# Kernel tuning notes

Hardware: AMD Instinct MI355X
Metric: run time of the kernel (lower is better)

The kernel has to match this reference:

```python
import jax
import jax.numpy as jnp
from jax import lax

D_MODEL = 1024
BATCH = 2
SEQ = 16384
DEPTH = 2

GRID_W = 64
CTX_LEN = 256
Q_BLOCK = 128
WINDOW = 128
ROPE_BASE = 10000.0
EPS = 1e-6
NEG_INF = -1e30

MLA_HEADS = 8
MLA_NOPE = 64
MLA_ROPE = 32
MLA_V = 64
MLA_Q_RANK = 256
MLA_KV_RANK = 256

GQA_HEADS = 8
GQA_KV_HEADS = 2
GQA_DIM = 64

WIN_HEADS = 8
WIN_KV_HEADS = 2
WIN_DIM = 64

CONV_CH = 512
CONV_K = 3

AB_MIX = MLA_HEADS * MLA_V + GQA_HEADS * GQA_DIM
AB_SPLIT = (MLA_Q_RANK, MLA_KV_RANK, MLA_ROPE,
            GQA_HEADS * GQA_DIM, GQA_KV_HEADS * GQA_DIM, GQA_KV_HEADS * GQA_DIM,
            AB_MIX)
AB_IN = sum(AB_SPLIT)
CD_MIX = WIN_HEADS * WIN_DIM + CONV_CH
CD_SPLIT = (WIN_HEADS * WIN_DIM, WIN_KV_HEADS * WIN_DIM, WIN_KV_HEADS * WIN_DIM,
            CONV_CH, CONV_CH, CONV_CH, CD_MIX)
CD_IN = sum(CD_SPLIT)


def rmsnorm(x, gain=None):
    xf = x.astype(jnp.float32)
    y = xf * lax.rsqrt(jnp.mean(xf * xf, axis=-1, keepdims=True) + EPS)
    if gain is not None:
        y = y * gain.astype(jnp.float32)
    return y.astype(x.dtype)


def adaln(x, mod):
    shift, scale, gate = jnp.split(mod, 3, axis=-1)
    return rmsnorm(x) * (1.0 + scale) + shift, gate


def split_cols(t, sizes):
    out, off = [], 0
    for n in sizes:
        out.append(t[..., off:off + n])
        off += n
    return out


def grid_positions(n):
    rows = n // GRID_W
    row = jnp.repeat(jnp.arange(rows, dtype=jnp.float32), GRID_W)
    col = jnp.tile(jnp.arange(GRID_W, dtype=jnp.float32), rows)
    return row, col


def rope_1d(x, pos):
    half = x.shape[-1] // 2
    inv = ROPE_BASE ** (-jnp.arange(half, dtype=jnp.float32) / half)
    ang = pos[:, None] * inv[None, :]
    cos = jnp.cos(ang)[:, None, :].astype(x.dtype)
    sin = jnp.sin(ang)[:, None, :].astype(x.dtype)
    x1, x2 = x[..., :half], x[..., half:]
    return jnp.concatenate([x1 * cos - x2 * sin, x2 * cos + x1 * sin], axis=-1)


def axial_rope(x, row, col):
    half = x.shape[-1] // 2
    return jnp.concatenate([rope_1d(x[..., :half], row), rope_1d(x[..., half:], col)], axis=-1)


def rope_tail(x, rot_dim, row, col):
    return jnp.concatenate([x[..., :-rot_dim], axial_rope(x[..., -rot_dim:], row, col)], axis=-1)


def ctx_attention(q, k, v, sink=None):
    b, l, h, d = q.shape
    hk = k.shape[2]
    g = h // hk
    qg = q.reshape(b, l, hk, g, d)
    s = jnp.einsum('bqkgd,bnkd->bkgqn', qg, k, preferred_element_type=jnp.float32) * (d ** -0.5)
    if sink is not None:
        sk = jnp.broadcast_to(sink.reshape(hk, g).astype(jnp.float32)[None, :, :, None, None], (b, hk, g, l, 1))
        p = jax.nn.softmax(jnp.concatenate([s, sk], axis=-1), axis=-1)[..., :l]
    else:
        p = jax.nn.softmax(s, axis=-1)
    o = jnp.einsum('bkgqn,bnkd->bqkgd', p.astype(v.dtype), v)
    return o.reshape(b, l, h, v.shape[-1])


def joint_dense_attention(q, k, v, kc, vc):
    b, s, h, d = q.shape
    hk = k.shape[2]
    g = h // hk
    nb = s // Q_BLOCK
    kk = jnp.concatenate([kc, k], axis=1)
    vv = jnp.concatenate([vc, v], axis=1)
    qb = jnp.moveaxis(q.reshape(b, nb, Q_BLOCK, hk, g, d), 1, 0)

    def block(qi):
        sc = jnp.einsum('bqkgd,bnkd->bkgqn', qi, kk, preferred_element_type=jnp.float32) * (d ** -0.5)
        p = jax.nn.softmax(sc, axis=-1)
        return jnp.einsum('bkgqn,bnkd->bqkgd', p.astype(vv.dtype), vv)

    o = lax.map(block, qb)
    return jnp.moveaxis(o, 0, 1).reshape(b, s, h, v.shape[-1])


def joint_window_attention(q, k, v, kc, vc, sink):
    b, s, h, d = q.shape
    hk = k.shape[2]
    g = h // hk
    nb = s // Q_BLOCK
    l = kc.shape[1]
    pad = ((0, 0), (Q_BLOCK, Q_BLOCK), (0, 0), (0, 0))
    kp, vp = jnp.pad(k, pad), jnp.pad(v, pad)

    def bands(t):
        return jnp.concatenate(
            [t[:, j * Q_BLOCK: j * Q_BLOCK + s].reshape(b, nb, Q_BLOCK, hk, t.shape[-1]) for j in range(3)], axis=2)

    kb = jnp.moveaxis(bands(kp), 1, 0)
    vb = jnp.moveaxis(bands(vp), 1, 0)
    qb = jnp.moveaxis(q.reshape(b, nb, Q_BLOCK, hk, g, d), 1, 0)
    blk = jnp.arange(nb)[:, None, None] * Q_BLOCK
    qpos = blk + jnp.arange(Q_BLOCK)[None, :, None]
    kpos = blk - Q_BLOCK + jnp.arange(3 * Q_BLOCK)[None, None, :]
    mask = (jnp.abs(qpos - kpos) <= WINDOW) & (kpos >= 0) & (kpos < s)
    sink_l = sink.reshape(hk, g).astype(jnp.float32)
    scale = d ** -0.5

    def block(args):
        qi, ki, vi, mi = args
        s_loc = jnp.einsum('bqkgd,bmkd->bkgqm', qi, ki, preferred_element_type=jnp.float32) * scale
        s_loc = jnp.where(mi[None, None, None], s_loc, NEG_INF)
        s_ctx = jnp.einsum('bqkgd,blkd->bkgql', qi, kc, preferred_element_type=jnp.float32) * scale
        s_snk = jnp.broadcast_to(sink_l[None, :, :, None, None], (b, hk, g, Q_BLOCK, 1))
        p = jax.nn.softmax(jnp.concatenate([s_ctx, s_loc, s_snk], axis=-1), axis=-1)
        return (jnp.einsum('bkgql,blkd->bqkgd', p[..., :l].astype(vc.dtype), vc)
                + jnp.einsum('bkgqm,bmkd->bqkgd', p[..., l:l + 3 * Q_BLOCK].astype(vi.dtype), vi))

    o = lax.map(block, (qb, kb, vb, mask))
    return jnp.moveaxis(o, 0, 1).reshape(b, s, h, v.shape[-1])


def short_conv(u, w):
    ch = u.shape[-1]
    return lax.conv_general_dilated(u, w[:, None, :].astype(u.dtype), window_strides=(1,),
                                    padding=((CONV_K // 2, CONV_K // 2),),
                                    dimension_numbers=('NWC', 'WIO', 'NWC'), feature_group_count=ch)


def heads_ab(pp, cq_gain, ckv_gain, w_uq, w_ukv, q_gain, k_gain, qg_gain, kg_gain):
    cq, ckv, kr, gq, gk, gv, gate = split_cols(pp, AB_SPLIT)
    lead = pp.shape[:-1]
    qa = (rmsnorm(cq, cq_gain) @ w_uq).reshape(lead + (MLA_HEADS, MLA_NOPE + MLA_ROPE))
    kv = (rmsnorm(ckv, ckv_gain) @ w_ukv).reshape(lead + (MLA_HEADS, MLA_NOPE + MLA_V))
    kr_h = jnp.broadcast_to(kr[..., None, :], lead + (MLA_HEADS, MLA_ROPE))
    ka = jnp.concatenate([kv[..., :MLA_NOPE], kr_h], axis=-1)
    va = kv[..., MLA_NOPE:]
    qb = rmsnorm(gq.reshape(lead + (GQA_HEADS, GQA_DIM)), qg_gain)
    kb = rmsnorm(gk.reshape(lead + (GQA_KV_HEADS, GQA_DIM)), kg_gain)
    vb = gv.reshape(lead + (GQA_KV_HEADS, GQA_DIM))
    return rmsnorm(qa, q_gain), rmsnorm(ka, k_gain), va, qb, kb, vb, gate


def ab_layer(x, xc, mod, mod_c, w_in, w_out, cq_gain, ckv_gain, w_uq, w_ukv, q_gain, k_gain,
             qg_gain, kg_gain, row, col, update_ctx):
    b, s, _ = x.shape
    h, gate = adaln(x, mod)
    hc, gate_c = adaln(xc, mod_c)
    wts = (cq_gain, ckv_gain, w_uq, w_ukv, q_gain, k_gain, qg_gain, kg_gain)
    qa, ka, va, qb, kb, vb, g = heads_ab(h @ w_in, *wts)
    qac, kac, vac, qbc, kbc, vbc, gc = heads_ab(hc @ w_in, *wts)
    qa, ka = rope_tail(qa, MLA_ROPE, row, col), rope_tail(ka, MLA_ROPE, row, col)
    qb, kb = axial_rope(qb, row, col), axial_rope(kb, row, col)
    oa = joint_dense_attention(qa, ka, va, kac, vac).reshape(b, s, -1)
    ob = joint_dense_attention(qb, kb, vb, kbc, vbc).reshape(b, s, -1)
    mix = jnp.concatenate([oa, ob], axis=-1) * jax.nn.silu(g)
    x = x + gate * (mix @ w_out)
    if update_ctx:
        l = xc.shape[1]
        oac = ctx_attention(qac, kac, vac).reshape(b, l, -1)
        obc = ctx_attention(qbc, kbc, vbc).reshape(b, l, -1)
        mixc = jnp.concatenate([oac, obc], axis=-1) * jax.nn.silu(gc)
        xc = xc + gate_c * (mixc @ w_out)
    return x, xc


def heads_cd(pp, q_gain, k_gain):
    pq, pk, pv, gb, gcc, gh, gate = split_cols(pp, CD_SPLIT)
    lead = pp.shape[:-1]
    q = rmsnorm(pq.reshape(lead + (WIN_HEADS, WIN_DIM)), q_gain)
    k = rmsnorm(pk.reshape(lead + (WIN_KV_HEADS, WIN_DIM)), k_gain)
    v = pv.reshape(lead + (WIN_KV_HEADS, WIN_DIM))
    return q, k, v, gb, gcc, gh, gate


def cd_layer(x, xc, mod, mod_c, w_in, w_out, q_gain, k_gain, sink, conv_w, row, col, update_ctx):
    b, s, _ = x.shape
    h, gate = adaln(x, mod)
    hc, gate_c = adaln(xc, mod_c)
    q, k, v, gb, gcv, gh, g = heads_cd(h @ w_in, q_gain, k_gain)
    qc, kc, vc, gbc, gcvc, ghc, gc = heads_cd(hc @ w_in, q_gain, k_gain)
    q, k = axial_rope(q, row, col), axial_rope(k, row, col)
    oc = joint_window_attention(q, k, v, kc, vc, sink).reshape(b, s, -1)
    od = gb * short_conv(gcv * gh, conv_w)
    mix = jnp.concatenate([oc, od], axis=-1) * jax.nn.silu(g)
    x = x + gate * (mix @ w_out)
    if update_ctx:
        l = xc.shape[1]
        occ = ctx_attention(qc, kc, vc, sink).reshape(b, l, -1)
        odc = gbc * short_conv(gcvc * ghc, conv_w)
        mixc = jnp.concatenate([occ, odc], axis=-1) * jax.nn.silu(gc)
        xc = xc + gate_c * (mixc @ w_out)
    return x, xc


def setup_inputs(seed: int = 0) -> dict:
    key = jax.random.key(seed)
    ks = iter(jax.random.split(key, 32))
    f32 = jnp.float32
    n_ab = (DEPTH + 1) // 2
    n_cd = DEPTH // 2

    def nrm(shape, scale):
        return jax.random.normal(next(ks), shape, f32) * scale

    def gain(shape):
        return 1.0 + 0.1 * jax.random.normal(next(ks), shape, f32)

    return {
        'x': nrm((BATCH, SEQ, D_MODEL), 1.0),
        'c': nrm((BATCH, D_MODEL), 1.0),
        'ctx': nrm((BATCH, CTX_LEN, D_MODEL), 1.0),
        'c_ctx': nrm((D_MODEL,), 1.0),
        'mod_w': nrm((DEPTH, D_MODEL, 3 * D_MODEL), D_MODEL ** -0.5),
        'mod_b': nrm((DEPTH, 3 * D_MODEL), 0.02),
        'ab_w_in': nrm((n_ab, D_MODEL, AB_IN), D_MODEL ** -0.5),
        'ab_w_out': nrm((n_ab, AB_MIX, D_MODEL), AB_MIX ** -0.5),
        'mla_cq_gain': gain((n_ab, MLA_Q_RANK)),
        'mla_ckv_gain': gain((n_ab, MLA_KV_RANK)),
        'mla_w_uq': nrm((n_ab, MLA_Q_RANK, MLA_HEADS * (MLA_NOPE + MLA_ROPE)), MLA_Q_RANK ** -0.5),
        'mla_w_ukv': nrm((n_ab, MLA_KV_RANK, MLA_HEADS * (MLA_NOPE + MLA_V)), MLA_KV_RANK ** -0.5),
        'mla_q_gain': gain((n_ab, MLA_NOPE + MLA_ROPE)),
        'mla_k_gain': gain((n_ab, MLA_NOPE + MLA_ROPE)),
        'gqa_q_gain': gain((n_ab, GQA_DIM)),
        'gqa_k_gain': gain((n_ab, GQA_DIM)),
        'cd_w_in': nrm((n_cd, D_MODEL, CD_IN), D_MODEL ** -0.5),
        'cd_w_out': nrm((n_cd, CD_MIX, D_MODEL), CD_MIX ** -0.5),
        'win_q_gain': gain((n_cd, WIN_DIM)),
        'win_k_gain': gain((n_cd, WIN_DIM)),
        'win_sink': nrm((n_cd, WIN_HEADS), 0.5),
        'conv_w': nrm((n_cd, CONV_K, CONV_CH), CONV_K ** -0.5),
    }


def reference(x, c, ctx, c_ctx, mod_w, mod_b, ab_w_in, ab_w_out, mla_cq_gain, mla_ckv_gain,
              mla_w_uq, mla_w_ukv, mla_q_gain, mla_k_gain, gqa_q_gain, gqa_k_gain,
              cd_w_in, cd_w_out, win_q_gain, win_k_gain, win_sink, conv_w):
    n = x.shape[1]
    row, col = grid_positions(n)
    sc = jax.nn.silu(c)
    scc = jax.nn.silu(c_ctx)
    xc = ctx
# ... rest of the reference not shown
```

## Files before the change

### kernel.hip

```cpp
#include <hip/hip_runtime.h>
#include <hip/hip_cooperative_groups.h>
#include <cstdio>
#include <cstdint>
namespace cg = cooperative_groups;

typedef unsigned short u16;
using bf16x8 = __attribute__((ext_vector_type(8))) short;
using s16x4  = __attribute__((ext_vector_type(4))) short;
using f32x16 = __attribute__((ext_vector_type(16))) float;
using u32x4  = __attribute__((ext_vector_type(4))) unsigned;
using u32x2  = __attribute__((ext_vector_type(2))) unsigned;

constexpr int NB = 2, SEQ = 16384, DM = 1024, CL = 256;
constexpr int NLAT = NB * SEQ;
constexpr int NROW = NLAT + NB * CL;
constexpr int KVLEN = CL + SEQ;
constexpr int KV2LEN = KVLEN + 128;
constexpr int LD_AB = 2432, LD_CD = 3328;
constexpr float EPS = 1e-6f;
constexpr float QS_A = 0.14724461f;
constexpr float QS_B = 0.18033688f;
constexpr float LOG2E = 1.4426950408889634f;

constexpr size_t OFF_MODV      = 0;
constexpr size_t OFF_WT_IN_AB  = 73728;
constexpr size_t OFF_WT_OUT_AB = OFF_WT_IN_AB + (size_t)LD_AB * 1024 * 2;
constexpr size_t OFF_WT_UQ     = OFF_WT_OUT_AB + (size_t)1024 * 1024 * 2;
constexpr size_t OFF_WT_UKV    = OFF_WT_UQ + (size_t)768 * 256 * 2;
constexpr size_t OFF_WT_IN_CD  = OFF_WT_UKV + (size_t)1024 * 256 * 2;
constexpr size_t OFF_WT_OUT_CD = OFF_WT_IN_CD + (size_t)3328 * 1024 * 2;
constexpr size_t OFF_XC1       = OFF_WT_OUT_CD + (size_t)1024 * 1024 * 2;
constexpr size_t OFF_H         = OFF_XC1 + (size_t)512 * 1024 * 4;
constexpr size_t OFF_PP        = OFF_H + (size_t)NROW * 1024 * 2;
constexpr size_t OFF_QA        = OFF_PP + (size_t)NROW * 3328 * 2;
constexpr size_t OFF_QCA       = OFF_QA + (size_t)NB * 8 * SEQ * 96 * 2;
constexpr size_t OFF_KA        = OFF_QCA + (size_t)NB * 8 * CL * 96 * 2;
constexpr size_t OFF_VA        = OFF_KA + (size_t)NB * 8 * KVLEN * 96 * 2;
constexpr size_t OFF_QB        = OFF_VA + (size_t)NB * 8 * KVLEN * 64 * 2;
constexpr size_t OFF_QCB       = OFF_QB + (size_t)NB * 8 * SEQ * 64 * 2;
constexpr size_t OFF_KB        = OFF_QCB + (size_t)NB * 8 * CL * 64 * 2;
constexpr size_t OFF_VB        = OFF_KB + (size_t)NB * 2 * KVLEN * 64 * 2;
constexpr size_t OFF_END       = OFF_VB + (size_t)NB * 2 * KVLEN * 64 * 2;
constexpr size_t OFF_Q2        = OFF_QA;
constexpr size_t OFF_K2        = OFF_Q2 + (size_t)NB * 8 * SEQ * 64 * 2;
constexpr size_t OFF_V2        = OFF_K2 + (size_t)NB * 2 * KV2LEN * 64 * 2;
constexpr size_t OFF_X1B       = OFF_QA + ((size_t)64 << 20);
static_assert(OFF_V2 + (size_t)NB * 2 * KV2LEN * 64 * 2 <= OFF_X1B && OFF_X1B + (size_t)NLAT * 1024 * 2 <= OFF_END, "x1 alias");
static_assert(OFF_V2 + (size_t)NB * 2 * KV2LEN * 64 * 2 <= OFF_END, "alias overflow");

constexpr int LDS_BYTES = 98304;
#ifndef MULTI_LAUNCH
#define MULTI_LAUNCH 0
#endif

struct Params {
  const float *x, *c, *ctx, *c_ctx, *mod_w, *mod_b, *ab_w_in, *ab_w_out, *cq_gain, *ckv_gain, *w_uq, *w_ukv,
      *q_gain, *k_gain, *gq_gain, *gk_gain, *cd_w_in, *cd_w_out, *win_q_gain, *win_k_gain, *win_sink, *conv_w;
  float* out;
  char* ws;
  int ph_lo, ph_hi;
};

#define SBAR() __builtin_amdgcn_sched_barrier(0)
__device__ __forceinline__ int crow(int r, int hi) { return (r & 3) + 8 * (r >> 2) + 4 * hi; }
typedef float f32x2_t __attribute__((ext_vector_type(2)));
typedef __bf16 bf16x2_t __attribute__((ext_vector_type(2)));
__device__ __forceinline__ unsigned cvtpk(float lo, float hi) { f32x2_t v = {lo, hi}; bf16x2_t b = __builtin_convertvector(v, bf16x2_t); return __builtin_bit_cast(unsigned, b); }
__device__ __forceinline__ u16 f2bf(float x) { return (u16)(cvtpk(x, 0.f) & 0xffffu); }
__device__ __forceinline__ float bf2f(u16 x) { return __uint_as_float(((unsigned)x) << 16); }
__device__ __forceinline__ float bflo(unsigned w) { return __uint_as_float(w << 16); }
__device__ __forceinline__ float bfhi(unsigned w) { return __uint_as_float(w & 0xffff0000u); }
__device__ __forceinline__ float wave_sum(float v) {
#pragma unroll
  for (int o = 32; o >= 1; o >>= 1) v += __shfl_xor(v, o);
  return v;
}
__device__ __forceinline__ int opaque_tid() { int t = threadIdx.x; asm volatile("" : "+v"(t)); return t; }
__device__ __forceinline__ float vmaxabs(const float* g, int n) { float m = 0.f; for (int i = 0; i < n; ++i) m = fmaxf(m, fabsf(g[i])); return m; }
__device__ __forceinline__ float silu_f(float g) { return g / (1.f + __expf(-g)); }


__device__ __forceinline__ void gbar(unsigned* cnt, unsigned target) {
  asm volatile("s_waitcnt vmcnt(0)" ::: "memory");
  __syncthreads();
  if (threadIdx.x == 0) {
    __builtin_amdgcn_fence(__ATOMIC_RELEASE, "agent");
    asm volatile("s_waitcnt vmcnt(0)" ::: "memory");
    __hip_atomic_fetch_add(cnt, 1u, __ATOMIC_RELAXED, __HIP_MEMORY_SCOPE_AGENT);
    unsigned sp = 0;
    while (__hip_atomic_load(cnt, __ATOMIC_RELAXED, __HIP_MEMORY_SCOPE_AGENT) < target) { __builtin_amdgcn_s_sleep(1); if (++sp > (1u << 24)) break; }
    __builtin_amdgcn_fence(__ATOMIC_ACQUIRE, "agent");
    asm volatile("s_waitcnt vmcnt(0)" ::: "memory");
  }
  __syncthreads();
}

__device__ void mod_unit(const Params& p, int u, char* lds) {
  const int tid = opaque_tid();
  const int layer = u / 96, n0 = (u % 96) * 32, col = tid & 31, ks = tid >> 5;
  const float* W = p.mod_w + (size_t)layer * 1024 * 3072 + n0 + col;
  float a0 = 0, a1 = 0, a2 = 0;
  for (int k = ks * 64; k < ks * 64 + 64; ++k) {
    float w = W[(size_t)k * 3072];
    a0 += silu_f(p.c[k]) * w; a1 += silu_f(p.c[1024 + k]) * w; a2 += silu_f(p.c_ctx[k]) * w;
  }
  float* red = (float*)lds;
  red[(0 * 16 + ks) * 32 + col] = a0; red[(1 * 16 + ks) * 32 + col] = a1; red[(2 * 16 + ks) * 32 + col] = a2;
  __syncthreads();
  if (tid < 96) {
    int w = tid >> 5, cc = tid & 31; float s = 0;
    for (int i = 0; i < 16; ++i) s += red[(w * 16 + i) * 32 + cc];
    float* modv = (float*)(p.ws + OFF_MODV);
    modv[(layer * 3 + w) * 3072 + n0 + cc] = s + p.mod_b[layer * 3072 + n0 + cc];
  }
  __syncthreads();
}

__device__ void transpose_unit(const Params& p, int u, char* lds) {
  const float* src; const float* gain = nullptr; int K, N; u16* dst; int ul;
  if (u < 608)       { ul = u;        src = p.ab_w_in;  K = 1024; N = 2336; dst = (u16*)(p.ws + OFF_WT_IN_AB); }
  else if (u < 864)  { ul = u - 608;  src = p.ab_w_out; K = 1024; N = 1024; dst = (u16*)(p.ws + OFF_WT_OUT_AB); }
  else if (u < 912)  { ul = u - 864;  src = p.w_uq;     K = 256;  N = 768;  dst = (u16*)(p.ws + OFF_WT_UQ); gain = p.cq_gain; }
  else if (u < 976)  { ul = u - 912;  src = p.w_ukv;    K = 256;  N = 1024; dst = (u16*)(p.ws + OFF_WT_UKV); gain = p.ckv_gain; }
  else if (u < 1808) { ul = u - 976;  src = p.cd_w_in;  K = 1024; N = 3328; dst = (u16*)(p.ws + OFF_WT_IN_CD); }
  else               { ul = u - 1808; src = p.cd_w_out; K = 1024; N = 1024; dst = (u16*)(p.ws + OFF_WT_OUT_CD); }
  const int nkt = K / 64, kt = ul % nkt, nt = ul / nkt, k0 = kt * 64, n0 = nt * 64, tid = opaque_tid();
  float* tile = (float*)lds;
#pragma unroll
  for (int e = 0; e < 8; ++e) {
    int i = (tid >> 6) + 8 * e, j = tid & 63, n = n0 + j;
    float v = (n < N) ? src[(size_t)(k0 + i) * N + n] : 0.f;
    if (gain) v *= gain[k0 + i];
    tile[i * 65 + j] = v;
  }
  __syncthreads();
#pragma unroll
  for (int e = 0; e < 8; ++e) {
    int i2 = (tid >> 6) + 8 * e, j2 = tid & 63;
    dst[(size_t)(n0 + i2) * K + k0 + j2] = f2bf(tile[j2 * 65 + i2]);
  }
  __syncthreads();
}

__device__ void adaln_phase(const float* xlat, const u16* xlat_bf, const float* xctx, const float* modl, u16* H) {
  const int tid = opaque_tid(), lane = tid & 63, gw = blockIdx.x * 8 + (tid >> 6), nw = gridDim.x * 8;
  for (int r = gw; r < NROW; r += nw) {
    if (xlat_bf != nullptr && r < NLAT) {
      const float* m = modl + (r >> 14) * 3072;
      u32x4 w[2]; float f[16]; float ss = 0;
#pragma unroll
      for (int i = 0; i < 2; ++i) w[i] = *(const u32x4*)(xlat_bf + (size_t)r * 1024 + 8 * (lane + 64 * i));
#pragma unroll
      for (int i = 0; i < 2; ++i)
#pragma unroll
        for (int e = 0; e < 4; ++e) { f[i * 8 + 2 * e] = bflo(w[i][e]); f[i * 8 + 2 * e + 1] = bfhi(w[i][e]); }
#pragma unroll
      for (int e = 0; e < 16; ++e) ss += f[e] * f[e];
      ss = wave_sum(ss);
      const float rstd = rsqrtf(ss * (1.f / 1024) + EPS);
#pragma unroll
      for (int i = 0; i < 2; ++i) {
        const int c = 8 * (lane + 64 * i);
        const float4 sh0 = *(const float4*)(m + c), sh1 = *(const float4*)(m + c + 4), sc0 = *(const float4*)(m + 1024 + c), sc1 = *(const float4*)(m + 1024 + c + 4);
        const float shv[8] = {sh0.x, sh0.y, sh0.z, sh0.w, sh1.x, sh1.y, sh1.z, sh1.w}, scv[8] = {sc0.x, sc0.y, sc0.z, sc0.w, sc1.x, sc1.y, sc1.z, sc1.w};
        float y[8];
#pragma unroll
        for (int e = 0; e < 8; ++e) y[e] = f[i * 8 + e] * rstd * (1.f + scv[e]) + shv[e];
        const u32x4 o = {cvtpk(y[0], y[1]), cvtpk(y[2], y[3]), cvtpk(y[4], y[5]), cvtpk(y[6], y[7])};
        *(u32x4*)(H + (size_t)r * 1024 + c) = o;
      }
      continue;
    }
    const float* src = r < NLAT ? xlat + (size_t)r * 1024 : xctx + (size_t)(r - NLAT) * 1024;
    const float* m = modl + (r < NLAT ? (r >> 14) : 2) * 3072;
    float4 v[4]; float ss = 0;
#pragma unroll
    for (int i = 0; i < 4; ++i) { v[i] = ((const float4*)src)[lane + 64 * i]; ss += v[i].x * v[i].x + v[i].y * v[i].y + v[i].z * v[i].z + v[i].w * v[i].w; }
    ss = wave_sum(ss);
    const float rstd = rsqrtf(ss * (1.f / 1024) + EPS);
#pragma unroll
    for (int i = 0; i < 4; ++i) {
      int c = 4 * (lane + 64 * i);
      float4 sh = *(const float4*)(m + c), sc = *(const float4*)(m + 1024 + c);
      float y0 = v[i].x * rstd * (1.f + sc.x) + sh.x, y1 = v[i].y * rstd * (1.f + sc.y) + sh.y;
      float y2 = v[i].z * rstd * (1.f + sc.z) + sh.z, y3 = v[i].w * rstd * (1.f + sc.w) + sh.w;
      u32x2 o = {cvtpk(y0, y1), cvtpk(y2, y3)};
      *(u32x2*)(H + (size_t)r * 1024 + c) = o;
    }
  }
}

#define GSWZ(row, colB) ((row) * 128 + ((colB) ^ ((((row) >> 1) & 7) << 4)))
struct ResPre { float4 v[16]; u32x2 w[16]; };
struct GPre { bf16x8 ra[4], rb[2]; };
__device__ __forceinline__ void gemm_preload(const u16* __restrict__ A, int lda, const u16* __restrict__ Bt, int ldb, int m0, int n0, GPre& g) {
  const int tid = opaque_tid(), srow = tid >> 3, sch = tid & 7;
  const u16* ap = A + (size_t)(m0 + srow) * lda + sch * 8;
  const u16* bp = Bt + (size_t)(n0 + srow) * ldb + sch * 8;
#pragma unroll
  for (int i = 0; i < 4; ++i) g.ra[i] = *(const bf16x8*)(ap + (size_t)(64 * i) * lda);
#pragma unroll
  for (int i = 0; i < 2; ++i) g.rb[i] = *(const bf16x8*)(bp + (size_t)(64 * i) * ldb);
}
// ... 265 lines not shown
      for (int j = 0; j < 3; ++j) {
        const int sj = s + j - 1;
        if (sj >= 0 && sj < SEQ) {
          const u16* pj = pp + (ptrdiff_t)(j - 1) * LD_CD;
          u32x4 a = *(const u32x4*)(pj + 1280 + c0), bb = *(const u32x4*)(pj + 1792 + c0);
#pragma unroll
          for (int e = 0; e < 4; ++e) {
            y[2 * e]     += bflo(a[e]) * bflo(bb[e]) * cw[j][2 * e];
            y[2 * e + 1] += bfhi(a[e]) * bfhi(bb[e]) * cw[j][2 * e + 1];
          }
        }
      }
      u32x4 gbv = *(const u32x4*)(pp + 768 + c0), gt = *(const u32x4*)(pp + 2304 + 512 + c0);
      u32x4 o;
#pragma unroll
      for (int e = 0; e < 4; ++e) {
        float v0 = bflo(gbv[e]) * y[2 * e] * silu_f(bflo(gt[e]));
        float v1 = bfhi(gbv[e]) * y[2 * e + 1] * silu_f(bfhi(gt[e]));
        o[e] = cvtpk(v0, v1);
      }
      *(u32x4*)(MIX + (size_t)r * 1024 + 512 + c0) = o;
    }
  }
}

#define KSWZ(row, colB) ((row) * 272 + (colB))
__device__ __forceinline__ int v_st2(int k, int c) { const int kk = k; return ((kk >> 3) * 2 + (c >> 5)) * 512 + ((kk & 7) * 32 + (c & 31)) * 2; }
__device__ __forceinline__ int v_rd_base(int lane) { return ((lane & 3) << 3) | (((lane >> 2) & 3) << 6) | (((lane >> 4) & 1) << 5) | (((lane >> 5) & 1) << 8); }
constexpr int v_rd_off2(int d0, int ks, int half) { return d0 * 512 + ks * 2048 + half * 1024; }
template <int OFF> __device__ __forceinline__ s16x4 tr_read(int vb) {
  s16x4 r; asm volatile("ds_read_b64_tr_b16 %0, %1 offset:%2" : "=&v"(r) : "v"(vb), "i"(OFF) : "memory"); return r;
}
template <int D0> __device__ __forceinline__ void pv_one(f32x16& od, int vb, bf16x8 pa0, bf16x8 pa1, bf16x8 pa2, bf16x8 pa3) {
  const s16x4 l0 = tr_read<v_rd_off2(D0, 0, 0)>(vb), h0 = tr_read<v_rd_off2(D0, 0, 1)>(vb), l1 = tr_read<v_rd_off2(D0, 1, 0)>(vb), h1 = tr_read<v_rd_off2(D0, 1, 1)>(vb);
  const s16x4 l2 = tr_read<v_rd_off2(D0, 2, 0)>(vb), h2 = tr_read<v_rd_off2(D0, 2, 1)>(vb), l3 = tr_read<v_rd_off2(D0, 3, 0)>(vb), h3 = tr_read<v_rd_off2(D0, 3, 1)>(vb);
  asm volatile("s_waitcnt lgkmcnt(0)" ::: "memory"); SBAR();
#define PK(L, H) (bf16x8){L[0], L[1], L[2], L[3], H[0], H[1], H[2], H[3]}
  od = __builtin_amdgcn_mfma_f32_32x32x16_bf16(pa0, PK(l0, h0), od, 0, 0, 0);
  od = __builtin_amdgcn_mfma_f32_32x32x16_bf16(pa1, PK(l1, h1), od, 0, 0, 0);
  od = __builtin_amdgcn_mfma_f32_32x32x16_bf16(pa2, PK(l2, h2), od, 0, 0, 0);
  od = __builtin_amdgcn_mfma_f32_32x32x16_bf16(pa3, PK(l3, h3), od, 0, 0, 0);
#undef PK
}
__device__ __forceinline__ void pv_all(f32x16* o, int vb, bf16x8 pa0, bf16x8 pa1, bf16x8 pa2, bf16x8 pa3) {
  pv_one<0>(o[0], vb, pa0, pa1, pa2, pa3); pv_one<1>(o[1], vb, pa0, pa1, pa2, pa3);
}
__device__ __forceinline__ void pv_exp(f32x16* o, int vb, bf16x8 pa0, bf16x8 pa1, bf16x8 pa2, bf16x8 pa3, f32x16& n0, f32x16& n1) {
#define PK(L, H) (bf16x8){L[0], L[1], L[2], L[3], H[0], H[1], H[2], H[3]}
  { const s16x4 l0 = tr_read<v_rd_off2(0, 0, 0)>(vb), h0 = tr_read<v_rd_off2(0, 0, 1)>(vb), l1 = tr_read<v_rd_off2(0, 1, 0)>(vb), h1 = tr_read<v_rd_off2(0, 1, 1)>(vb);
    const s16x4 l2 = tr_read<v_rd_off2(0, 2, 0)>(vb), h2 = tr_read<v_rd_off2(0, 2, 1)>(vb), l3 = tr_read<v_rd_off2(0, 3, 0)>(vb), h3 = tr_read<v_rd_off2(0, 3, 1)>(vb);
#pragma unroll
    for (int r = 0; r < 8; ++r) n0[r] = __builtin_amdgcn_exp2f(n0[r]);
    asm volatile("s_waitcnt lgkmcnt(0)" ::: "memory"); SBAR();
    o[0] = __builtin_amdgcn_mfma_f32_32x32x16_bf16(pa0, PK(l0, h0), o[0], 0, 0, 0);
    o[0] = __builtin_amdgcn_mfma_f32_32x32x16_bf16(pa1, PK(l1, h1), o[0], 0, 0, 0);
    o[0] = __builtin_amdgcn_mfma_f32_32x32x16_bf16(pa2, PK(l2, h2), o[0], 0, 0, 0);
    o[0] = __builtin_amdgcn_mfma_f32_32x32x16_bf16(pa3, PK(l3, h3), o[0], 0, 0, 0); }
  { const s16x4 l0 = tr_read<v_rd_off2(1, 0, 0)>(vb), h0 = tr_read<v_rd_off2(1, 0, 1)>(vb), l1 = tr_read<v_rd_off2(1, 1, 0)>(vb), h1 = tr_read<v_rd_off2(1, 1, 1)>(vb);
    const s16x4 l2 = tr_read<v_rd_off2(1, 2, 0)>(vb), h2 = tr_read<v_rd_off2(1, 2, 1)>(vb), l3 = tr_read<v_rd_off2(1, 3, 0)>(vb), h3 = tr_read<v_rd_off2(1, 3, 1)>(vb);
#pragma unroll
    for (int r = 8; r < 16; ++r) n0[r] = __builtin_amdgcn_exp2f(n0[r]);
    asm volatile("s_waitcnt lgkmcnt(0)" ::: "memory"); SBAR();
    o[1] = __builtin_amdgcn_mfma_f32_32x32x16_bf16(pa0, PK(l0, h0), o[1], 0, 0, 0);
    o[1] = __builtin_amdgcn_mfma_f32_32x32x16_bf16(pa1, PK(l1, h1), o[1], 0, 0, 0);
    o[1] = __builtin_amdgcn_mfma_f32_32x32x16_bf16(pa2, PK(l2, h2), o[1], 0, 0, 0);
    o[1] = __builtin_amdgcn_mfma_f32_32x32x16_bf16(pa3, PK(l3, h3), o[1], 0, 0, 0); }
#undef PK
#pragma unroll
  for (int r = 0; r < 16; ++r) n1[r] = __builtin_amdgcn_exp2f(n1[r]);
}

__device__ __forceinline__ void expall(f32x16& p0, f32x16& p1) {
#pragma unroll
  for (int r = 0; r < 16; ++r) p0[r] = __builtin_amdgcn_exp2f(p0[r]);
#pragma unroll
  for (int r = 0; r < 16; ++r) p1[r] = __builtin_amdgcn_exp2f(p1[r]);
}
__device__ __forceinline__ void finishSM(f32x16& p0, f32x16& p1, float& lsum, bf16x8& pa0, bf16x8& pa1, bf16x8& pa2, bf16x8& pa3) {
  float ps = 0;
#pragma unroll
  for (int r = 0; r < 16; ++r) ps += p0[r];
#pragma unroll
  for (int r = 0; r < 16; ++r) ps += p1[r];
  lsum += ps;
#define PK4(P, BASE, OUT) do { u32x4 w = {cvtpk(P[BASE + 0], P[BASE + 1]), cvtpk(P[BASE + 2], P[BASE + 3]), cvtpk(P[BASE + 4], P[BASE + 5]), cvtpk(P[BASE + 6], P[BASE + 7])}; \
    OUT = *reinterpret_cast<bf16x8*>(&w); } while (0)
  PK4(p0, 0, pa0); PK4(p0, 8, pa1); PK4(p1, 0, pa2); PK4(p1, 8, pa3);
#undef PK4
}
template <int NQK>
__device__ __forceinline__ void qkt(f32x16& p0, f32x16& p1, const char* Ks, const bf16x8* qr, int r32, int hi, const float shift) {
  p0 = f32x16{}; p1 = f32x16{};
#pragma unroll
  for (int d0 = 0; d0 < NQK; ++d0) { int cb = (d0 * 16 + hi * 8) * 2;
    bf16x8 b0 = *reinterpret_cast<const bf16x8*>(Ks + KSWZ(r32, cb));
    bf16x8 b1 = *reinterpret_cast<const bf16x8*>(Ks + KSWZ(32 + r32, cb));
    p0 = __builtin_amdgcn_mfma_f32_32x32x16_bf16(b0, qr[d0], p0, 0, 0, 0);
    p1 = __builtin_amdgcn_mfma_f32_32x32x16_bf16(b1, qr[d0], p1, 0, 0, 0); }
  if (__builtin_expect(shift != 0.f, 0)) {
#pragma unroll
    for (int r = 0; r < 16; ++r) { p0[r] -= shift; p1[r] -= shift; }
  }
}

#define PK4X(P, BASE, OUT) do { u32x4 w_ = {cvtpk(P[BASE + 0], P[BASE + 1]), cvtpk(P[BASE + 2], P[BASE + 3]), cvtpk(P[BASE + 4], P[BASE + 5]), cvtpk(P[BASE + 6], P[BASE + 7])}; \
    OUT = *reinterpret_cast<bf16x8*>(&w_); } while (0)
template <int NQK>
__device__ __forceinline__ void qkt_fin(f32x16& n0, f32x16& n1, const char* Ks, const bf16x8* qr, int r32, int hi, const float shift,
                                        f32x16& o0, f32x16& o1, float& lsum, bf16x8& pa0, bf16x8& pa1, bf16x8& pa2, bf16x8& pa3) {
  n0 = f32x16{}; n1 = f32x16{};
  float ps = 0.f;
  bf16x8 kc0 = *reinterpret_cast<const bf16x8*>(Ks + KSWZ(r32, (hi * 8) * 2));
  bf16x8 kc1 = *reinterpret_cast<const bf16x8*>(Ks + KSWZ(32 + r32, (hi * 8) * 2));
#pragma unroll
  for (int d0 = 0; d0 < NQK; ++d0) {
    bf16x8 kn0 = kc0, kn1 = kc1;
    if (d0 + 1 < NQK) { const int cb = ((d0 + 1) * 16 + hi * 8) * 2;
      kn0 = *reinterpret_cast<const bf16x8*>(Ks + KSWZ(r32, cb)); kn1 = *reinterpret_cast<const bf16x8*>(Ks + KSWZ(32 + r32, cb)); }
    n0 = __builtin_amdgcn_mfma_f32_32x32x16_bf16(kc0, qr[d0], n0, 0, 0, 0);
    n1 = __builtin_amdgcn_mfma_f32_32x32x16_bf16(kc1, qr[d0], n1, 0, 0, 0);
#define PIN(X) asm volatile("" : "+v"(X))
    if (NQK == 6) {
      if (d0 == 0) { PK4X(o0, 0, pa0); }
      if (d0 == 1) { PIN(o0); PK4X(o0, 8, pa1); }
      if (d0 == 2) { _Pragma("unroll") for (int r = 0; r < 16; ++r) ps += o0[r]; }
      if (d0 == 3) { PIN(o1); PK4X(o1, 0, pa2); _Pragma("unroll") for (int r = 0; r < 8; ++r) ps += o1[r]; }
      if (d0 == 4) { PIN(o1); PK4X(o1, 8, pa3); _Pragma("unroll") for (int r = 8; r < 16; ++r) ps += o1[r]; }
    } else {
      if (d0 == 0) { PK4X(o0, 0, pa0); PK4X(o0, 8, pa1); }
      if (d0 == 1) { _Pragma("unroll") for (int r = 0; r < 16; ++r) ps += o0[r]; }
      if (d0 == 2) { PIN(o1); PK4X(o1, 0, pa2); _Pragma("unroll") for (int r = 0; r < 8; ++r) ps += o1[r]; }
      if (d0 == 3) { PIN(o1); PK4X(o1, 8, pa3); _Pragma("unroll") for (int r = 8; r < 16; ++r) ps += o1[r]; }
    }
#undef PIN
    asm volatile("" : "+v"(ps), "+v"(pa0), "+v"(pa1), "+v"(pa2), "+v"(pa3));
    kc0 = kn0; kc1 = kn1;
    SBAR();
  }
  lsum += ps;
  if (__builtin_expect(shift != 0.f, 0)) {
#pragma unroll
    for (int r = 0; r < 16; ++r) { n0[r] -= shift; n1[r] -= shift; }
  }
}

template <int NQK, int MODE, int LDG>
__device__ __forceinline__ void attn_body(const u16* __restrict__ Qb, const u16* __restrict__ Kh, const u16* __restrict__ Vh,
                                          const int NT, const int q0, const float sink2, const float mbound,
                                          u16* __restrict__ mix0, const u16* __restrict__ gate0, char* lds) {
  constexpr int DK = NQK * 16;
  constexpr int SHM_V = 8192, SHM_K = 17408;
  int tid_ = threadIdx.x; asm volatile("" : "+v"(tid_));
  const int tid = tid_, wid = __builtin_amdgcn_readfirstlane(tid >> 6), lane = tid & 63, r32 = lane & 31, hi = lane >> 5;
  char* V_lds = lds; char* K_lds = lds + 3 * SHM_V;
  float* wsf = (float*)(lds + 3 * SHM_V + 3 * SHM_K) + wid * 64; float* li_l = wsf;
  float lsum = 0; f32x16 o[2] = {}; bf16x8 qr[NQK];
  const float shift = mbound > 80.f ? mbound - 80.f : 0.f;
  const u16* Qw = Qb + (size_t)(wid * 32 + r32) * DK + hi * 8;
#pragma unroll
  for (int d0 = 0; d0 < NQK; ++d0) qr[d0] = *(const bf16x8*)(Qw + d0 * 16);
  const int srow = tid >> 3, sc8 = tid & 7;
  const int kst0 = KSWZ(srow, sc8 * 16), kst1 = KSWZ(srow, 128 + sc8 * 16), vst = v_st2(srow, sc8 * 8);
  const int vb0 = (int)(uintptr_t)V_lds + v_rd_base(lane);
  const bool k1on = (NQK == 6) && (sc8 < 4);
  const unsigned koff0 = srow * DK + sc8 * 8, voff0 = srow * 64 + sc8 * 8;
  struct { bf16x8 k0, k1, v0; } st[1];
#define TROW(j) (MODE == 0 ? (j) * 64 : ((j) < 4 ? (j) * 64 : q0 + 128 + ((j) - 4) * 64))
#define SLOAD(i, kr) do { const u16* kp_ = Kh + (unsigned)((kr) * DK); st[i].k0 = *(const bf16x8*)(kp_ + koff0);   \
    if (k1on) st[i].k1 = *(const bf16x8*)(kp_ + koff0 + 64);                                                           \
    const u16* vp_ = Vh + (unsigned)((kr) * 64); st[i].v0 = *(const bf16x8*)(vp_ + voff0); } while (0)
#define SWRITE(b, i) do { *(bf16x8*)(K_lds + (b) * SHM_K + kst0) = st[i].k0; if (k1on) *(bf16x8*)(K_lds + (b) * SHM_K + kst1) = st[i].k1; \
    *(bf16x8*)(V_lds + (b) * SHM_V + vst) = st[i].v0; } while (0)
#define MASKT(P0, P1, j) do { if (MODE == 1 && (j) >= 4) { const int kb_ = q0 - 128 + ((j) - 4) * 64, qp_ = q0 + wid * 32 + r32;    \
    _Pragma("unroll") for (int r = 0; r < 16; ++r) { int k0_ = kb_ + crow(r, hi), k1_ = k0_ + 32; int d0_ = qp_ - k0_, d1_ = qp_ - k1_; \
      bool ok0 = (d0_ <= 128) && (d0_ >= -128) && (k0_ >= 0) && (k0_ < SEQ); bool ok1 = (d1_ <= 128) && (d1_ >= -128) && (k1_ >= 0) && (k1_ < SEQ); \
      P0[r] = ok0 ? P0[r] : -1e30f; P1[r] = ok1 ? P1[r] : -1e30f; } } } while (0)
  f32x16 pA0, pA1, pB0, pB1; bf16x8 pa0, pa1, pa2, pa3;
  __syncthreads();
  SLOAD(0, TROW(0)); asm volatile("s_waitcnt vmcnt(0)" ::: "memory"); SWRITE(0, 0);
  SLOAD(0, TROW(1)); SWRITE(1, 0);
  if (2 < NT) SLOAD(0, TROW(2));
  __syncthreads();
  qkt<NQK>(pA0, pA1, K_lds, qr, r32, hi, shift); MASKT(pA0, pA1, 0); expall(pA0, pA1);
  int sm1 = 0, s0 = 1, sp1 = 2;
  for (int j = 1; j + 1 < NT; j += 2) {
    SBAR(); SWRITE(sp1, 0); SBAR();
    qkt_fin<NQK>(pB0, pB1, K_lds + s0 * SHM_K, qr, r32, hi, shift, pA0, pA1, lsum, pa0, pa1, pa2, pa3); MASKT(pB0, pB1, j); SBAR();
    SLOAD(0, TROW(j + 2)); SBAR();
    pv_exp(o, vb0 + sm1 * SHM_V, pa0, pa1, pa2, pa3, pB0, pB1);
    __syncthreads();
    { const int t = sm1; sm1 = s0; s0 = sp1; sp1 = t; }
    SBAR(); SWRITE(sp1, 0); SBAR();
    qkt_fin<NQK>(pA0, pA1, K_lds + s0 * SHM_K, qr, r32, hi, shift, pB0, pB1, lsum, pa0, pa1, pa2, pa3); MASKT(pA0, pA1, j + 1); SBAR();
    if (j + 3 < NT) SLOAD(0, TROW(j + 3)); SBAR();
    pv_exp(o, vb0 + sm1 * SHM_V, pa0, pa1, pa2, pa3, pA0, pA1);
    __syncthreads();
    { const int t = sm1; sm1 = s0; s0 = sp1; sp1 = t; }
  }
  SBAR(); qkt_fin<NQK>(pB0, pB1, K_lds + s0 * SHM_K, qr, r32, hi, shift, pA0, pA1, lsum, pa0, pa1, pa2, pa3); MASKT(pB0, pB1, NT - 1); SBAR();
  pv_all(o, vb0 + sm1 * SHM_V, pa0, pa1, pa2, pa3); expall(pB0, pB1);
  finishSM(pB0, pB1, lsum, pa0, pa1, pa2, pa3); SBAR();
  pv_all(o, vb0 + s0 * SHM_V, pa0, pa1, pa2, pa3);
  float l_reg;
  { auto rr = __builtin_amdgcn_permlane32_swap(__float_as_uint(lsum), __float_as_uint(lsum), false, false);
    l_reg = __uint_as_float(rr[0]) + __uint_as_float(rr[1]); }
  if (MODE == 1) l_reg += __builtin_amdgcn_exp2f(sink2 - shift);
  if (hi == 0) li_l[r32] = l_reg; asm volatile("s_waitcnt lgkmcnt(0)" ::: "memory");
  float rli[16];
#pragma unroll
  for (int r = 0; r < 16; ++r) rli[r] = __builtin_amdgcn_rcpf(li_l[crow(r, hi)]);
#pragma unroll
  for (int r = 0; r < 16; ++r) { const int orow = wid * 32 + crow(r, hi);
#pragma unroll
    for (int d0 = 0; d0 < 2; ++d0) {
      const float g = bf2f(gate0[(size_t)orow * LDG + d0 * 32 + r32]);
      mix0[(size_t)orow * 1024 + d0 * 32 + r32] = f2bf(o[d0][r] * rli[r] * silu_f(g));
    } }
#undef TROW
#undef SLOAD
#undef SWRITE
#undef MASKT
}

__global__ void __launch_bounds__(512, 1) mega(Params p) {
  extern __shared__ __attribute__((aligned(16))) char lds[];
  cg::grid_group grid = cg::this_grid();
  const int bid = blockIdx.x, nblk = gridDim.x;
  char* ws = p.ws;
  float* modv = (float*)(ws + OFF_MODV);
  u16* H = (u16*)(ws + OFF_H);
  u16* PP = (u16*)(ws + OFF_PP);
  float* XC1 = (float*)(ws + OFF_XC1);
  unsigned* gcnt = (unsigned*)(ws + OFF_END);
  if (bid == 0 && threadIdx.x == 0) __hip_atomic_store(gcnt, 0u, __ATOMIC_RELAXED, __HIP_MEMORY_SCOPE_AGENT);

  if (p.ph_lo <= 0 && 0 < p.ph_hi) {
  for (int u = bid; u < 192; u += nblk) mod_unit(p, u, lds);
  }
  if (p.ph_lo <= 0 && 0 + 1 < p.ph_hi) grid.sync();
  if (p.ph_lo <= 1 && 1 < p.ph_hi) {
  for (int u = bid; u < 2064; u += nblk) transpose_unit(p, u, lds);
  adaln_phase(p.x, nullptr, p.ctx, modv, H);
  }
  if (p.ph_lo <= 1 && 1 + 1 < p.ph_hi) gbar(gcnt, 1u * gridDim.x);
  if (p.ph_lo <= 2 && 2 < p.ph_hi) {
  { TileIter ti(130, 19); GPre g; int nt = 0, mt = 0; const u16* Wt = (const u16*)(ws + OFF_WT_IN_AB);
    if (ti.valid()) { ti.get(mt, nt); gemm_preload(H, 1024, Wt, 1024, mt * 256, nt * 128, g); }
    while (ti.valid()) {
      f32x16 acc[2][2]; const int m0 = mt * 256, n0 = nt * 128;
      gemm_tile<0>(H, 1024, Wt, 1024, 1024, m0, n0, acc, lds, g);
      ti.next(); if (ti.valid()) { ti.get(mt, nt); gemm_preload(H, 1024, Wt, 1024, mt * 256, nt * 128, g); }
      epi_bf16(acc, PP, LD_AB, m0, n0, lds);
    } }
  }
  if (p.ph_lo <= 2 && 2 + 1 < p.ph_hi) gbar(gcnt, 2u * gridDim.x);
  if (p.ph_lo <= 3 && 3 < p.ph_hi) {
  { TileIter ti(130, 14); GPre g; int nt = 0, mt = 0;
    const u16* Wq = (const u16*)(ws + OFF_WT_UQ); const u16* Wkv = (const u16*)(ws + OFF_WT_UKV);
    if (ti.valid()) { ti.get(mt, nt); gemm_preload(nt < 6 ? PP : PP + 256, LD_AB, nt < 6 ? Wq : Wkv, 256, mt * 256, (nt < 6 ? nt : nt - 6) * 128, g); }
    while (ti.valid()) {
      f32x16 acc[2][2]; const int m0 = mt * 256, cn = nt, n0 = (nt < 6 ? nt : nt - 6) * 128;
      gemm_tile<0>(cn < 6 ? PP : PP + 256, LD_AB, cn < 6 ? Wq : Wkv, 256, 256, m0, n0, acc, lds, g);
      ti.next(); if (ti.valid()) { ti.get(mt, nt); gemm_preload(nt < 6 ? PP : PP + 256, LD_AB, nt < 6 ? Wq : Wkv, 256, mt * 256, (nt < 6 ? nt : nt - 6) * 128, g); }
      if (cn < 6) epi_bf16(acc, H, 768, m0, n0, lds); else epi_bf16(acc, (u16*)p.out, 1024, m0, n0, lds);
    } }
  }
  if (p.ph_lo <= 3 && 3 + 1 < p.ph_hi) gbar(gcnt, 3u * gridDim.x);
  if (p.ph_lo <= 4 && 4 < p.ph_hi) {
  finalize0(p);
  }
  if (p.ph_lo <= 4 && 4 + 1 < p.ph_hi) gbar(gcnt, 4u * gridDim.x);
  if (p.ph_lo <= 5 && 5 < p.ph_hi) {
  const float mbA = LOG2E * 9.7979590f * 1.02f * vmaxabs(p.q_gain, 96) * vmaxabs(p.k_gain, 96);
  const float mbB = LOG2E * 8.f * 1.02f * vmaxabs(p.gq_gain, 64) * vmaxabs(p.gk_gain, 64);
  for (int it = bid; it < 2080; it += nblk) {
    int b, h, kvh, nt, qoff; bool mla, isctx;
    if (it < 2048) {
      const int round = it >> 8, blk = it & 255, xcd = blk & 7, cl = blk >> 3;
      isctx = false; nt = KVLEN / 64;
      if (round < 4) { const int pair = xcd * 2 + (round >> 1); b = pair >> 3; h = pair & 7; kvh = h; qoff = ((round & 1) * 32 + cl) * 256; mla = true; }
      else { const int g = round - 4, pi = xcd >> 1, idx = (xcd & 1) * 128 + g * 32 + cl; b = pi >> 1; kvh = pi & 1; h = kvh * 4 + (idx >> 6); qoff = (idx & 63) * 256; mla = false; }
    } else {
      const int ci = it - 2048; b = (ci >> 3) & 1; h = ci & 7; mla = ci < 16; kvh = mla ? h : (h >> 2); isctx = true; nt = CL / 64; qoff = 0;
    }
    const size_t r0 = isctx ? (size_t)NLAT + b * CL : (size_t)b * SEQ + qoff;
    const size_t qrow = isctx ? (size_t)(b * 8 + h) * CL : (size_t)(b * 8 + h) * SEQ + qoff;
    if (mla) {
      const u16* Qp = (const u16*)(ws + (isctx ? OFF_QCA : OFF_QA)) + qrow * 96;
      attn_body<6, 0, LD_AB>(Qp, (const u16*)(ws + OFF_KA) + (size_t)(b * 8 + kvh) * KVLEN * 96, (const u16*)(ws + OFF_VA) + (size_t)(b * 8 + kvh) * KVLEN * 64,
                             nt, 0, 0.f, mbA, H + r0 * 1024 + h * 64, PP + r0 * LD_AB + 1312 + h * 64, lds);
    } else {
      const u16* Qp = (const u16*)(ws + (isctx ? OFF_QCB : OFF_QB)) + qrow * 64;
      attn_body<4, 0, LD_AB>(Qp, (const u16*)(ws + OFF_KB) + (size_t)(b * 2 + kvh) * KVLEN * 64, (const u16*)(ws + OFF_VB) + (size_t)(b * 2 + kvh) * KVLEN * 64,
                             nt, 0, 0.f, mbB, H + r0 * 1024 + 512 + h * 64, PP + r0 * LD_AB + 1312 + 512 + h * 64, lds);
    }
  }
  }
  if (p.ph_lo <= 5 && 5 + 1 < p.ph_hi) gbar(gcnt, 5u * gridDim.x);
  if (p.ph_lo <= 6 && 6 < p.ph_hi) {
  { TileIter ti(130, 8); GPre g; int nt = 0, mt = 0; const u16* Wt = (const u16*)(ws + OFF_WT_OUT_AB);
    if (ti.valid()) { ti.get(mt, nt); gemm_preload(H, 1024, Wt, 1024, mt * 256, nt * 128, g); }
    while (ti.valid()) {
      f32x16 acc[2][2]; const int m0 = mt * 256, n0 = nt * 128; const bool lat = m0 < NLAT;
      const int tid_ = opaque_tid(), wid_ = tid_ >> 6, lane_ = tid_ & 63;
      const size_t eoff = (size_t)((lat ? m0 : m0 - NLAT) + (wid_ & 3) * 64 + (lane_ >> 4)) * 1024 + n0 + (wid_ >> 2) * 64 + 4 * (lane_ & 15);
      ResPre rp;
      gemm_tile<1>(H, 1024, Wt, 1024, 1024, m0, n0, acc, lds, g, (lat ? p.x : p.ctx) + eoff, &rp);
      ti.next(); if (ti.valid()) { ti.get(mt, nt); gemm_preload(H, 1024, Wt, 1024, mt * 256, nt * 128, g); }
      if (lat) epi_res<false, true>(acc, rp, (u16*)(ws + OFF_X1B) + eoff, modv + (m0 >> 14) * 3072 + 2048, n0, lds);
      else epi_res<false, false>(acc, rp, XC1 + eoff, modv + 2 * 3072 + 2048, n0, lds);
    } }
  }
  if (p.ph_lo <= 6 && 6 + 1 < p.ph_hi) gbar(gcnt, 6u * gridDim.x);
  if (p.ph_lo <= 7 && 7 < p.ph_hi) {
  adaln_phase(nullptr, (const u16*)(ws + OFF_X1B), XC1, modv + 3 * 3072, H);
  }
  if (p.ph_lo <= 7 && 7 + 1 < p.ph_hi) gbar(gcnt, 7u * gridDim.x);
  if (p.ph_lo <= 8 && 8 < p.ph_hi) {
  { TileIter ti(130, 26); GPre g; int nt = 0, mt = 0; const u16* Wt = (const u16*)(ws + OFF_WT_IN_CD);
    if (ti.valid()) { ti.get(mt, nt); gemm_preload(H, 1024, Wt, 1024, mt * 256, nt * 128, g); }
    while (ti.valid()) {
      f32x16 acc[2][2]; const int m0 = mt * 256, n0 = nt * 128;
      gemm_tile<0>(H, 1024, Wt, 1024, 1024, m0, n0, acc, lds, g);
      ti.next(); if (ti.valid()) { ti.get(mt, nt); gemm_preload(H, 1024, Wt, 1024, mt * 256, nt * 128, g); }
      epi_bf16(acc, PP, LD_CD, m0, n0, lds);
    } }
  }
  if (p.ph_lo <= 8 && 8 + 1 < p.ph_hi) gbar(gcnt, 8u * gridDim.x);
  if (p.ph_lo <= 9 && 9 < p.ph_hi) {
  finalize1(p);
  }
  if (p.ph_lo <= 9 && 9 + 1 < p.ph_hi) gbar(gcnt, 9u * gridDim.x);
  if (p.ph_lo <= 10 && 10 < p.ph_hi) {
  const float mbW = LOG2E * 8.f * 1.02f * vmaxabs(p.win_q_gain, 64) * vmaxabs(p.win_k_gain, 64);
  for (int it = bid; it < 1024; it += nblk) {
    const int g = it >> 8, blk = it & 255, xcd = blk & 7, cl = blk >> 3;
    const int pi = xcd >> 1, b = pi >> 1, kvh = pi & 1, idx = (xcd & 1) * 128 + g * 32 + cl;
    const int h = kvh * 4 + (idx >> 6), qblk = idx & 63;
    const size_t r0 = (size_t)b * SEQ + qblk * 256;
    attn_body<4, 1, LD_CD>((const u16*)(ws + OFF_Q2) + ((size_t)(b * 8 + h) * SEQ + qblk * 256) * 64,
                    (const u16*)(ws + OFF_K2) + (size_t)(b * 2 + kvh) * KV2LEN * 64, (const u16*)(ws + OFF_V2) + (size_t)(b * 2 + kvh) * KV2LEN * 64,
                    12, qblk * 256, p.win_sink[h] * LOG2E, mbW, H + r0 * 1024 + h * 64, PP + r0 * LD_CD + 2304 + h * 64, lds);
  }
  }
  if (p.ph_lo <= 10 && 10 + 1 < p.ph_hi) gbar(gcnt, 10u * gridDim.x);
  if (p.ph_lo <= 11 && 11 < p.ph_hi) {
  { TileIter ti(128, 8); GPre g; int nt = 0, mt = 0; const u16* Wt = (const u16*)(ws + OFF_WT_OUT_CD);
    if (ti.valid()) { ti.get(mt, nt); gemm_preload(H, 1024, Wt, 1024, mt * 256, nt * 128, g); }
    while (ti.valid()) {
      f32x16 acc[2][2]; const int m0 = mt * 256, n0 = nt * 128;
      const int tid_ = opaque_tid(), wid_ = tid_ >> 6, lane_ = tid_ & 63;
      const size_t eoff = (size_t)(m0 + (wid_ & 3) * 64 + (lane_ >> 4)) * 1024 + n0 + (wid_ >> 2) * 64 + 4 * (lane_ & 15);
      ResPre rp;
      gemm_tile<2>(H, 1024, Wt, 1024, 1024, m0, n0, acc, lds, g, (const u16*)(ws + OFF_X1B) + eoff, &rp);
      ti.next(); if (ti.valid()) { ti.get(mt, nt); gemm_preload(H, 1024, Wt, 1024, mt * 256, nt * 128, g); }
// ... 43 lines not shown
```

Baseline: 4.378 ms.

## Deepen attention K/V LDS ring to five stages with one barrier per two tiles

Expands the attention kernel's K/V shared-memory ring buffer from three to five slots and keeps two register staging sets in flight. The loop now processes two KV tiles per __syncthreads instead of one, and it prefetches further ahead. This is meant to hide global-load latency and halve barrier overhead. In exchange LDS use grows from 96 KB to 128 KB, which may lower occupancy, and the extra staging registers add register pressure.

Measured after the change: 4.344 ms. Within noise of the previous version (-0.8%).

```diff
diff --git a/kernel.hip b/kernel.hip
--- a/kernel.hip
+++ b/kernel.hip
@@ -48,7 +48,7 @@
 static_assert(OFF_V2 + (size_t)NB * 2 * KV2LEN * 64 * 2 <= OFF_X1B && OFF_X1B + (size_t)NLAT * 1024 * 2 <= OFF_END, "x1 alias");
 static_assert(OFF_V2 + (size_t)NB * 2 * KV2LEN * 64 * 2 <= OFF_END, "alias overflow");
 
-constexpr int LDS_BYTES = 98304;
+constexpr int LDS_BYTES = 131072;
 #ifndef MULTI_LAUNCH
 #define MULTI_LAUNCH 0
 #endif
@@ -620,8 +620,8 @@
   constexpr int SHM_V = 8192, SHM_K = 17408;
   int tid_ = threadIdx.x; asm volatile("" : "+v"(tid_));
   const int tid = tid_, wid = __builtin_amdgcn_readfirstlane(tid >> 6), lane = tid & 63, r32 = lane & 31, hi = lane >> 5;
-  char* V_lds = lds; char* K_lds = lds + 3 * SHM_V;
-  float* wsf = (float*)(lds + 3 * SHM_V + 3 * SHM_K) + wid * 64; float* li_l = wsf;
+  char* V_lds = lds; char* K_lds = lds + 5 * SHM_V;
+  float* wsf = (float*)(lds + 5 * SHM_V + 5 * SHM_K) + wid * 64; float* li_l = wsf;
   float lsum = 0; f32x16 o[2] = {}; bf16x8 qr[NQK];
   const float shift = mbound > 80.f ? mbound - 80.f : 0.f;
   const u16* Qw = Qb + (size_t)(wid * 32 + r32) * DK + hi * 8;
@@ -632,7 +632,7 @@
   const int vb0 = (int)(uintptr_t)V_lds + v_rd_base(lane);
   const bool k1on = (NQK == 6) && (sc8 < 4);
   const unsigned koff0 = srow * DK + sc8 * 8, voff0 = srow * 64 + sc8 * 8;
-  struct { bf16x8 k0, k1, v0; } st[1];
+  struct { bf16x8 k0, k1, v0; } st[2];
 #define TROW(j) (MODE == 0 ? (j) * 64 : ((j) < 4 ? (j) * 64 : q0 + 128 + ((j) - 4) * 64))
 #define SLOAD(i, kr) do { const u16* kp_ = Kh + (unsigned)((kr) * DK); st[i].k0 = *(const bf16x8*)(kp_ + koff0);   \
     if (k1on) st[i].k1 = *(const bf16x8*)(kp_ + koff0 + 64);                                                           \
@@ -644,31 +644,35 @@
       bool ok0 = (d0_ <= 128) && (d0_ >= -128) && (k0_ >= 0) && (k0_ < SEQ); bool ok1 = (d1_ <= 128) && (d1_ >= -128) && (k1_ >= 0) && (k1_ < SEQ); \
       P0[r] = ok0 ? P0[r] : -1e30f; P1[r] = ok1 ? P1[r] : -1e30f; } } } while (0)
   f32x16 pA0, pA1, pB0, pB1; bf16x8 pa0, pa1, pa2, pa3;
+#define NXS(x) ((x) + 1 == 5 ? 0 : (x) + 1)
   __syncthreads();
   SLOAD(0, TROW(0)); asm volatile("s_waitcnt vmcnt(0)" ::: "memory"); SWRITE(0, 0);
   SLOAD(0, TROW(1)); SWRITE(1, 0);
-  if (2 < NT) SLOAD(0, TROW(2));
+  SLOAD(0, TROW(2)); SWRITE(2, 0);
+  if (3 < NT) SLOAD(0, TROW(3));
+  if (4 < NT) SLOAD(1, TROW(4));
   __syncthreads();
   qkt<NQK>(pA0, pA1, K_lds, qr, r32, hi, shift); MASKT(pA0, pA1, 0); expall(pA0, pA1);
-  int sm1 = 0, s0 = 1, sp1 = 2;
+  int c = 0;
   for (int j = 1; j + 1 < NT; j += 2) {
-    SBAR(); SWRITE(sp1, 0); SBAR();
-    qkt_fin<NQK>(pB0, pB1, K_lds + s0 * SHM_K, qr, r32, hi, shift, pA0, pA1, lsum, pa0, pa1, pa2, pa3); MASKT(pB0, pB1, j); SBAR();
-    SLOAD(0, TROW(j + 2)); SBAR();
-    pv_exp(o, vb0 + sm1 * SHM_V, pa0, pa1, pa2, pa3, pB0, pB1);
+    const int sj = NXS(c), sj1 = NXS(sj), sj2 = NXS(sj1), sj3 = NXS(sj2);
+    SBAR(); SWRITE(sj2, 0); if (j + 3 < NT) SWRITE(sj3, 1); SBAR();
+    qkt_fin<NQK>(pB0, pB1, K_lds + sj * SHM_K, qr, r32, hi, shift, pA0, pA1, lsum, pa0, pa1, pa2, pa3); MASKT(pB0, pB1, j); SBAR();
+    if (j + 4 < NT) SLOAD(0, TROW(j + 4)); SBAR();
+    pv_exp(o, vb0 + c * SHM_V, pa0, pa1, pa2, pa3, pB0, pB1);
+    SBAR();
+    qkt_fin<NQK>(pA0, pA1, K_lds + sj1 * SHM_K, qr, r32, hi, shift, pB0, pB1, lsum, pa0, pa1, pa2, pa3); MASKT(pA0, pA1, j + 1); SBAR();
+    if (j + 5 < NT) SLOAD(1, TROW(j + 5)); SBAR();
+    pv_exp(o, vb0 + sj * SHM_V, pa0, pa1, pa2, pa3, pA0, pA1);
     __syncthreads();
-    { const int t = sm1; sm1 = s0; s0 = sp1; sp1 = t; }
-    SBAR(); SWRITE(sp1, 0); SBAR();
-    qkt_fin<NQK>(pA0, pA1, K_lds + s0 * SHM_K, qr, r32, hi, shift, pB0, pB1, lsum, pa0, pa1, pa2, pa3); MASKT(pA0, pA1, j + 1); SBAR();
-    if (j + 3 < NT) SLOAD(0, TROW(j + 3)); SBAR();
-    pv_exp(o, vb0 + sm1 * SHM_V, pa0, pa1, pa2, pa3, pA0, pA1);
-    __syncthreads();
-    { const int t = sm1; sm1 = s0; s0 = sp1; sp1 = t; }
-  }
-  SBAR(); qkt_fin<NQK>(pB0, pB1, K_lds + s0 * SHM_K, qr, r32, hi, shift, pA0, pA1, lsum, pa0, pa1, pa2, pa3); MASKT(pB0, pB1, NT - 1); SBAR();
-  pv_all(o, vb0 + sm1 * SHM_V, pa0, pa1, pa2, pa3); expall(pB0, pB1);
-  finishSM(pB0, pB1, lsum, pa0, pa1, pa2, pa3); SBAR();
-  pv_all(o, vb0 + s0 * SHM_V, pa0, pa1, pa2, pa3);
+    c = sj1;
+  }
+  { const int sl = NXS(c);
+    SBAR(); qkt_fin<NQK>(pB0, pB1, K_lds + sl * SHM_K, qr, r32, hi, shift, pA0, pA1, lsum, pa0, pa1, pa2, pa3); MASKT(pB0, pB1, NT - 1); SBAR();
+    pv_all(o, vb0 + c * SHM_V, pa0, pa1, pa2, pa3); expall(pB0, pB1);
+    finishSM(pB0, pB1, lsum, pa0, pa1, pa2, pa3); SBAR();
+    pv_all(o, vb0 + sl * SHM_V, pa0, pa1, pa2, pa3); }
+#undef NXS
   float l_reg;
   { auto rr = __builtin_amdgcn_permlane32_swap(__float_as_uint(lsum), __float_as_uint(lsum), false, false);
     l_reg = __uint_as_float(rr[0]) + __uint_as_float(rr[1]); }
```
